# Kernel optimization log

Hardware: AMD Instinct MI355X
Metric: run time of the kernel (lower is better)

## Reference

```python
import math, functools
import jax, jax.numpy as jnp
from jax import lax
import numpy as np

D_MODEL = 1024
BATCH = 8
SEQ = 8192
DEPTH = 2

CTX_LEN = 256
GRID_W = 64
EPS = 1e-6

DA_HEADS = 4
DA_QK = 64
DA_V = 2 * DA_QK
DA_WIDTH = DA_HEADS * DA_V
Q_BLOCK = 128
ROPE_BASE = 10000.0

SSM_HEADS = 8
SSM_P = 64
SSM_WIDTH = SSM_HEADS * SSM_P
SSM_GROUPS = 2
SSM_N = 64
SSM_CONV = 3
SSM_CONV_DIM = SSM_WIDTH + 2 * SSM_GROUPS * SSM_N
SSM_CHUNK = 128

GLA_HEADS = 4
GLA_DK = 64
GLA_DV = 128
GLA_WIDTH = GLA_HEADS * GLA_DV
GLA_RANK = 16
GLA_GATE_NORM = 16.0
GLA_CHUNK = 64

IN_SPLITS = (
    2 * DA_HEADS * DA_QK, 2 * DA_HEADS * DA_QK, DA_WIDTH, DA_WIDTH,
    SSM_WIDTH, SSM_WIDTH, SSM_GROUPS * SSM_N, SSM_GROUPS * SSM_N, 2 * SSM_HEADS,
    GLA_HEADS * GLA_DK, GLA_HEADS * GLA_DK, GLA_WIDTH, GLA_WIDTH, 2 * GLA_RANK,
    D_MODEL, D_MODEL, D_MODEL)
IN_WIDTH = 4 * 512 + 2 * 512 + 2 * 128 + 16 + 2 * 256 + 2 * 512 + 32 + 3 * D_MODEL


def rmsnorm(x, w):
    xf = x.astype(jnp.float32)
    y = xf * lax.rsqrt(jnp.mean(xf * xf, axis=-1, keepdims=True) + EPS)
    return (y * w.astype(jnp.float32)).astype(x.dtype)


def group_rmsnorm(y, w, groups):
    shp = y.shape
    yg = y.reshape(*shp[:-1], groups, shp[-1] // groups)
    return rmsnorm(yg, w.reshape(groups, -1)).reshape(shp)


def split_cols(p, sizes):
    idx = np.cumsum(sizes)[:-1].tolist()
    return jnp.split(p, idx, axis=-1)


def rope_2d_tables(n, dtype):
    rows = n // GRID_W
    row = jnp.repeat(jnp.arange(rows), GRID_W)
    col = jnp.tile(jnp.arange(GRID_W), rows)
    pos = jnp.stack([row, col], axis=-1).astype(jnp.float32)
    nf = DA_QK // 4
    inv = ROPE_BASE ** (-jnp.arange(nf, dtype=jnp.float32) / nf)
    ang = jnp.broadcast_to(pos[:, :, None, None] * inv, (n, 2, 2, nf)).reshape(n, DA_QK)
    return jnp.cos(ang).astype(dtype), jnp.sin(ang).astype(dtype)


def apply_rope_2d(x, cos, sin):
    xr = x.reshape(*x.shape[:-1], 2, 2, DA_QK // 4)
    rot = jnp.stack([-xr[..., 1, :], xr[..., 0, :]], axis=-2).reshape(x.shape)
    return x * cos[:, None, :] + rot * sin[:, None, :]


def depthwise_conv_centred(x, w, b):
    y = lax.conv_general_dilated(x, w[:, None, :].astype(x.dtype), window_strides=(1,), padding='SAME',
                                 dimension_numbers=('NWC', 'WIO', 'NWC'), feature_group_count=x.shape[-1])
    return y + b.astype(x.dtype)


def diff_softmax_attend(q, k, v, lam):
    s = jnp.einsum('bqhd,bkhd->bhqk', q, k).astype(jnp.float32) * (DA_QK ** -0.5)
    pr = jax.nn.softmax(s, axis=-1)
    bsz, _, tq, tk = pr.shape
    pr = pr.reshape(bsz, DA_HEADS, 2, tq, tk)
    wts = pr[:, :, 0] - lam * pr[:, :, 1]
    return jnp.einsum('bhqk,bkhv->bqhv', wts.astype(v.dtype), v)


def da_heads(p):
    bsz, t = p[0].shape[:2]
    q = p[0].reshape(bsz, t, 2 * DA_HEADS, DA_QK)
    k = p[1].reshape(bsz, t, 2 * DA_HEADS, DA_QK)
    v = p[2].reshape(bsz, t, DA_HEADS, DA_V)
    return q, k, v


def da_post(o, z, norm_w, lam_init):
    o = rmsnorm(o, norm_w) * (1.0 - lam_init)
    return o.reshape(*o.shape[:2], DA_WIDTH) * jax.nn.silu(z)


def ssd_chunked(x, dt, bm, cm, h0, a, d_skip):
    f32 = jnp.float32
    bsz, t, nh, p = x.shape
    g, n = bm.shape[2], bm.shape[3]
    hg = nh // g
    L = SSM_CHUNK
    nc = t // L
    xf = x.astype(f32).reshape(bsz, nc, L, g, hg, p)
    dtc = dt.astype(f32).reshape(bsz, nc, L, g, hg)
    bc = bm.astype(f32).reshape(bsz, nc, L, g, n)
    cc = cm.astype(f32).reshape(bsz, nc, L, g, n)
    acs = jnp.cumsum(dtc * a.astype(f32).reshape(g, hg), axis=2)
    tri = jnp.tril(jnp.ones((L, L), dtype=bool))
    seg = acs[:, :, :, None] - acs[:, :, None, :]
    decay = jnp.exp(jnp.where(tri[:, :, None, None], seg, -jnp.inf))
    scores = jnp.einsum('bclgn,bcsgn->bclsg', cc, bc)
    wts = scores[..., None] * decay * dtc[:, :, None]
    y = jnp.einsum('bclsgh,bcsghp->bclghp', wts, xf)
    dte = jnp.exp(acs[:, :, -1:] - acs) * dtc
    states = jnp.einsum('bclgn,bclgh,bclghp->bcghpn', bc, dte, xf)
    chunk_decay = jnp.exp(acs[:, :, -1])

    def step(h, inp):
        st, dec = inp
        return dec[..., None, None] * h + st, h

    h_last, h_starts = lax.scan(step, h0, (jnp.moveaxis(states, 1, 0), jnp.moveaxis(chunk_decay, 1, 0)))
    h_starts = jnp.moveaxis(h_starts, 0, 1)
    y = y + jnp.einsum('bclgn,bcghpn,bclgh->bclghp', cc, h_starts, jnp.exp(acs))
    y = y + d_skip.astype(f32).reshape(g, hg)[:, :, None] * xf
    return y.reshape(bsz, t, nh, p).astype(x.dtype), h_last


def gla_chunked(q, k, v, g, h0):
    f32 = jnp.float32
    bsz, t, nh, dk = q.shape
    dv = v.shape[-1]
    L = GLA_CHUNK
    nc = t // L
    qf = q.astype(f32).reshape(bsz, nc, L, nh, dk) * (dk ** -0.5)
    kf = k.astype(f32).reshape(bsz, nc, L, nh, dk)
    vf = v.astype(f32).reshape(bsz, nc, L, nh, dv)
    gc = jnp.cumsum(g.astype(f32).reshape(bsz, nc, L, nh, dk), axis=2)
    q_dec = qf * jnp.exp(gc)
    k_dec = kf * jnp.exp(-gc)
    tri = jnp.tril(jnp.ones((L, L), dtype=bool))
    att = jnp.where(tri, jnp.einsum('bclhk,bcshk->bchls', q_dec, k_dec), 0.0)
    y = jnp.einsum('bchls,bcshv->bclhv', att, vf)
    g_last = gc[:, :, -1]
    k_end = kf * jnp.exp(g_last[:, :, None] - gc)
    states = jnp.einsum('bclhk,bclhv->bchkv', k_end, vf)

    def step(h, inp):
        st, dec = inp
        return dec[..., None] * h + st, h

    h_last, h_starts = lax.scan(step, h0, (jnp.moveaxis(states, 1, 0), jnp.moveaxis(jnp.exp(g_last), 1, 0)))
    h_starts = jnp.moveaxis(h_starts, 0, 1)
    y = y + jnp.einsum('bclhk,bchkv->bclhv', q_dec, h_starts)
    return y.reshape(bsz, t, nh, dv).astype(v.dtype), h_last


def scan_ctx_then_latent(scan, ctx_in, lat_in, h0, reverse):
    def flip(arrs):
        return tuple(jnp.flip(a, axis=1) for a in arrs)
    if reverse:
        ctx_in, lat_in = flip(ctx_in), flip(lat_in)
    y_ctx, h_ctx = scan(*ctx_in, h0)
    y_lat, _ = scan(*lat_in, h_ctx)
    if reverse:
        y_ctx, y_lat = jnp.flip(y_ctx, axis=1), jnp.flip(y_lat, axis=1)
    return y_ctx, y_lat


def ssm_prep(p, conv_w, conv_b, dt_bias):
    xbc = jax.nn.silu(depthwise_conv_centred(jnp.concatenate([p[4], p[6], p[7]], axis=-1), conv_w, conv_b))
    xs, bm, cm = jnp.split(xbc, [SSM_WIDTH, SSM_WIDTH + SSM_GROUPS * SSM_N], axis=-1)
    bsz, t = xs.shape[:2]
    dt = jax.nn.softplus(p[8].astype(jnp.float32).reshape(bsz, t, 2, SSM_HEADS) + dt_bias.astype(jnp.float32))
    return (xs.reshape(bsz, t, SSM_HEADS, SSM_P), bm.reshape(bsz, t, SSM_GROUPS, SSM_N),
            cm.reshape(bsz, t, SSM_GROUPS, SSM_N), dt)


def ssm_post(y, z, norm_w):
    y = y.reshape(*y.shape[:2], SSM_WIDTH) * jax.nn.silu(z)
    return group_rmsnorm(y, norm_w, SSM_GROUPS)


def gla_prep(p, w_gate, b_gate):
    bsz, t = p[9].shape[:2]
    q = p[9].reshape(bsz, t, GLA_HEADS, GLA_DK)
    k = p[10].reshape(bsz, t, GLA_HEADS, GLA_DK)
    v = p[11].reshape(bsz, t, GLA_HEADS, GLA_DV)
    lr = p[13].reshape(bsz, t, 2, GLA_RANK)
    g = jax.nn.log_sigmoid((jnp.einsum('btdr,drk->btdk', lr, w_gate) + b_gate).astype(jnp.float32)) / GLA_GATE_NORM
    return q, k, v, g.reshape(bsz, t, 2, GLA_HEADS, GLA_DK)


def gla_post(o, z, norm_w):
    o = rmsnorm(o, norm_w)
    return o.reshape(*o.shape[:2], GLA_WIDTH) * jax.nn.silu(z)


def merge_branches(o_da, o_ssm, o_gla, p, w_out_da, w_out_ssm, w_out_gla, w_o):
    u = (jax.nn.sigmoid(p[14]) * (o_da @ w_out_da)
         + jax.nn.sigmoid(p[15]) * (o_ssm @ w_out_ssm)
         + jax.nn.sigmoid(p[16]) * (o_gla @ w_out_gla))
    return u @ w_o


def hybrid_layer(x, cx, c, c_ctx, cos, sin, lam_init, need_ctx,
                 w_mod, b_mod, norm_w, w_in, da_lambda, da_norm_w, w_out_da,
                 conv_w, conv_b, dt_bias, a_log, d_skip, ssm_norm_w, w_out_ssm,
                 gla_w_gate, gla_b_gate, gla_norm_w, w_out_gla, w_o):
    f32 = jnp.float32
    bsz, n = x.shape[:2]
    shift, scale, gate = jnp.split((jax.nn.silu(c) @ w_mod + b_mod)[:, None, :], 3, axis=-1)
    shift_c, scale_c, gate_c = jnp.split(jax.nn.silu(c_ctx) @ w_mod + b_mod, 3, axis=-1)
    h = rmsnorm(x, norm_w) * (1.0 + scale) + shift
    hc = rmsnorm(cx, norm_w) * (1.0 + scale_c) + shift_c
    pl = split_cols(h @ w_in, IN_SPLITS)
    pc = split_cols(hc @ w_in, IN_SPLITS)

    q_l, k_l, v_l = da_heads(pl)
    q_l, k_l = apply_rope_2d(q_l, cos, sin), apply_rope_2d(k_l, cos, sin)
    q_c, k_c, v_c = da_heads(pc)
    lam_f = da_lambda.astype(f32)
    lam = jnp.exp(jnp.sum(lam_f[0] * lam_f[1])) - jnp.exp(jnp.sum(lam_f[2] * lam_f[3])) + lam_init
    k_all = jnp.concatenate([k_c, k_l], axis=1)
    v_all = jnp.concatenate([v_c, v_l], axis=1)
    nb = n // Q_BLOCK
    qb = jnp.swapaxes(q_l.reshape(bsz, nb, Q_BLOCK, 2 * DA_HEADS, DA_QK), 0, 1)
    o = lax.map(lambda qi: diff_softmax_attend(qi, k_all, v_all, lam), qb)
    a_lat = da_post(jnp.swapaxes(o, 0, 1).reshape(bsz, n, DA_HEADS, DA_V), pl[3], da_norm_w, lam_init)

    xs_l, b_l, c_l, dt_l = ssm_prep(pl, conv_w, conv_b, dt_bias)
    xs_c, b_c, c_c, dt_c = ssm_prep(pc, conv_w, conv_b, dt_bias)
    a_neg = -jnp.exp(a_log.astype(f32))
    h0_ssm = jnp.zeros((bsz, SSM_GROUPS, SSM_HEADS // SSM_GROUPS, SSM_P, SSM_N), f32)
    ys_c, ys_l = 0.0, 0.0
    for d in range(2):
        scan = functools.partial(ssd_chunked, a=a_neg[d], d_skip=d_skip[d])
        yc, yl = scan_ctx_then_latent(scan, (xs_c, dt_c[:, :, d], b_c, c_c),
                                      (xs_l, dt_l[:, :, d], b_l, c_l), h0_ssm, d == 1)
# ... rest of the reference not shown
```

## Files before the change

kernel.hip:

```cpp
#include <hip/hip_runtime.h>
#include <hip/hip_cooperative_groups.h>
#include <stdint.h>
#include <stdio.h>
namespace cg = cooperative_groups;

typedef unsigned short bf16;
using bf16x8 = __attribute__((ext_vector_type(8))) short;
using f32x16 = __attribute__((ext_vector_type(16))) float;
using u32x8 = __attribute__((ext_vector_type(8))) unsigned int;
#define DI __device__ __forceinline__
#define MFMA32(a, b, c) __builtin_amdgcn_mfma_f32_32x32x16_bf16((a), (b), (c), 0, 0, 0)

typedef __bf16 hbf16x2 __attribute__((ext_vector_type(2)));
typedef float f32x2 __attribute__((ext_vector_type(2)));
DI uint32_t pack2(float a, float b) { f32x2 v = {a, b}; return __builtin_bit_cast(uint32_t, __builtin_convertvector(v, hbf16x2)); }
DI bf16 f2b(float x) { return (bf16)(pack2(x, x) & 0xffffu); }
DI float blo(uint32_t u) { return __uint_as_float(u << 16); }
DI float bhi(uint32_t u) { return __uint_as_float(u & 0xffff0000u); }
DI float max3f(float a, float b, float c) { float r; asm("v_max3_f32 %0, %1, %2, %3" : "=v"(r) : "v"(a), "v"(b), "v"(c)); return r; }
DI float xhalf_max(float x) {
  const unsigned u = __float_as_uint(x);
  const auto r = __builtin_amdgcn_permlane32_swap(u, u, false, false);
  float m; asm("v_max_f32 %0, %1, %2" : "=v"(m) : "v"(__uint_as_float(r[0])), "v"(__uint_as_float(r[1]))); return m;
}
DI float siluf(float x) { return x / (1.f + __expf(-x)); }
DI float sigmf(float x) { return 1.f / (1.f + __expf(-x)); }

constexpr int NB = 8, SEQ = 8192, CTX = 256, DM = 1024;
constexpr int NL = NB * SEQ;
constexpr int NC = NB * CTX;
constexpr int NT = NL + NC;
constexpr int KEYS = CTX + SEQ;
constexpr int INW = 7984;
constexpr int N1 = 3456, N2 = 1536, N3 = 3072;
constexpr float EPS = 1e-6f;
constexpr float QSCALE = 0.125f * 1.4426950408889634f;

constexpr size_t al256(size_t x) { return (x + 255) & ~(size_t)255; }
constexpr size_t SZ_W1 = (size_t)N1 * 1024 * 2, SZ_W2 = (size_t)N2 * 1024 * 2, SZ_W3 = (size_t)N3 * 1024 * 2;
constexpr size_t SZ_WOUT = (size_t)1024 * 512 * 2, SZ_WO = (size_t)1024 * 1024 * 2;
constexpr size_t LW = SZ_W1 + SZ_W2 + SZ_W3 + 3 * SZ_WOUT + SZ_WO;
constexpr size_t OFF_W = 0;
constexpr size_t OFF_MOD = OFF_W + 2 * LW;
constexpr size_t OFF_ROPE = OFF_MOD + al256((size_t)2 * 9 * 3072 * 4);
constexpr size_t OFF_MISC = OFF_ROPE + (size_t)128 * 16 * 2 * 4;
constexpr size_t OFF_H = OFF_MISC + 256;
constexpr size_t OFF_QA = OFF_H + (size_t)NT * 1024 * 2;
constexpr size_t OFF_KA = OFF_QA + (size_t)NT * 512 * 2;
constexpr size_t OFF_VT = OFF_KA + (size_t)NT * 512 * 2;
constexpr size_t OFF_XBC = OFF_VT + (size_t)NT * 512 * 2;
constexpr size_t OFF_XBC2 = OFF_XBC + (size_t)NT * 768 * 2;
constexpr size_t OFF_GQ = OFF_XBC2 + (size_t)NT * 768 * 2;
constexpr size_t OFF_GK = OFF_GQ + (size_t)NT * 256 * 2;
constexpr size_t OFF_GV = OFF_GK + (size_t)NT * 256 * 2;
constexpr size_t OFF_DTLR = OFF_GV + (size_t)NT * 512 * 2;
constexpr size_t OFF_YSF = OFF_DTLR + (size_t)NT * 48 * 4;
constexpr size_t OFF_YSB = OFF_YSF + (size_t)NT * 512 * 2;
constexpr size_t OFF_YGF = OFF_YSB + (size_t)NT * 512 * 2;
constexpr size_t OFF_YGB = OFF_YGF + (size_t)NT * 512 * 2;
constexpr size_t OFF_CTX1 = OFF_YGB + (size_t)NT * 512 * 2;
constexpr size_t WS_TOTAL = OFF_CTX1 + (size_t)NC * 1024 * 4;
constexpr size_t OFF_Z = OFF_KA;
constexpr size_t OFF_U = OFF_GQ;
static_assert(WS_TOTAL <= ((size_t)1 << 30), "workspace too large");
static_assert((size_t)NT * 1536 * 2 <= OFF_XBC2 - OFF_KA, "Z overlay");
static_assert((size_t)NT * 1024 * 2 <= OFF_DTLR - OFF_GQ, "U overlay");

struct Params {
  const float *x, *c, *ctx, *c_ctx, *w_mod, *b_mod, *norm_w, *w_in, *da_lambda, *da_norm_w, *w_out_da;
  const float *conv_w, *conv_b, *dt_bias, *a_log, *ssm_d, *ssm_norm_w, *w_out_ssm;
  const float *gla_w_gate, *gla_b_gate, *gla_norm_w, *w_out_gla, *w_o, *final_norm_w;
  float* out;
  char* ws;
  int wid, pad_;
};
DI int tid_fresh(const Params& p, const int wid) {
  int t = wid * 64 + (int)__builtin_amdgcn_mbcnt_hi(~0u, __builtin_amdgcn_mbcnt_lo(~0u, 0u));
  asm volatile("" : "+v"(t));
  return t;
}

constexpr int LDS_BYTES = 70 * 1024;

DI int map_w1(int n) {
  if (n < 1536) return n;
  if (n < 2048) return 2048 + (n - 1536);
  if (n < 2304) return 3072 + (n - 2048);
  if (n < 3328) return 3344 + (n - 2304);
  if (n < 3344) return 3328 + (n - 3328);
  if (n < 3376) return 4880 + (n - 3344);
  return -1;
}
DI int map_w2(int n) {
  if (n < 512) return 1536 + n;
  if (n < 1024) return 2560 + (n - 512);
  return 4368 + (n - 1024);
}

DI void tr_tile(const Params& p, const int wid, const float* __restrict__ src, int ldsrc, bf16* __restrict__ dst, int K, int n0, int k0, int mapk, float* tile) {
  const int tid = tid_fresh(p, wid), tx = tid & 63, ty = tid >> 6;
  const int n = n0 + tx;
  int col = n;
  if (mapk == 1) col = map_w1(n); else if (mapk == 2) col = map_w2(n); else if (mapk == 3) col = 4912 + n;
#pragma unroll
  for (int i = 0; i < 16; ++i) {
    int kk = ty + 4 * i;
    tile[kk * 65 + tx] = (col >= 0) ? src[(size_t)(k0 + kk) * ldsrc + col] : 0.f;
  }
  __syncthreads();
#pragma unroll
  for (int i = 0; i < 16; ++i) {
    int nn = ty + 4 * i;
    dst[(size_t)(n0 + nn) * K + k0 + tx] = f2b(tile[tx * 65 + nn]);
  }
  __syncthreads();
}

constexpr int TR_PER_LAYER = 864 + 384 + 768 + 384 + 256;
constexpr int P0_ITEMS = 2 * TR_PER_LAYER + 96 + 1;

DI void phase0(const Params& p, const int wid, char* lds) {
  const int tid = tid_fresh(p, wid);
  float* fl = (float*)lds;
  for (int item = blockIdx.x; item < P0_ITEMS; item += gridDim.x) {
    if (item < 2 * TR_PER_LAYER) {
      const int layer = item / TR_PER_LAYER;
      int j = item % TR_PER_LAYER;
      char* wb = p.ws + OFF_W + (size_t)layer * LW;
      const float* win = p.w_in + (size_t)layer * 1024 * INW;
      if (j < 864) {
        tr_tile(p, wid, win, INW, (bf16*)wb, 1024, (j >> 4) * 64, (j & 15) * 64, 1, fl);
      } else if (j < 1248) {
        j -= 864;
        tr_tile(p, wid, win, INW, (bf16*)(wb + SZ_W1), 1024, (j >> 4) * 64, (j & 15) * 64, 2, fl);
      } else if (j < 2016) {
        j -= 1248;
        tr_tile(p, wid, win, INW, (bf16*)(wb + SZ_W1 + SZ_W2), 1024, (j >> 4) * 64, (j & 15) * 64, 3, fl);
      } else if (j < 2400) {
        j -= 2016;
        const int br = j >> 7, r = j & 127;
        const float* src = (br == 0 ? p.w_out_da : br == 1 ? p.w_out_ssm : p.w_out_gla) + (size_t)layer * 512 * 1024;
        tr_tile(p, wid, src, 1024, (bf16*)(wb + SZ_W1 + SZ_W2 + SZ_W3 + (size_t)br * SZ_WOUT), 512, (r >> 3) * 64, (r & 7) * 64, 0, fl);
      } else {
        j -= 2400;
        tr_tile(p, wid, p.w_o + (size_t)layer * 1024 * 1024, 1024, (bf16*)(wb + SZ_W1 + SZ_W2 + SZ_W3 + 3 * SZ_WOUT), 1024,
                (j >> 4) * 64, (j & 15) * 64, 0, fl);
      }
    } else if (item < 2 * TR_PER_LAYER + 96) {
      const int m = item - 2 * TR_PER_LAYER;
      const int layer = m / 48, nc = (m % 48) * 64;
      float* sc = fl;
      float* red = fl + 9 * 1024;
      for (int idx = tid; idx < 9 * 1024; idx += 256) {
        int j = idx >> 10, k = idx & 1023;
        float v = j < 8 ? p.c[j * 1024 + k] : p.c_ctx[k];
        sc[idx] = v / (1.f + expf(-v));
      }
      __syncthreads();
      const int tx = tid & 63, q = tid >> 6;
      float acc[9];
#pragma unroll
      for (int j = 0; j < 9; ++j) acc[j] = 0.f;
      const float* wm = p.w_mod + (size_t)layer * 1024 * 3072 + nc + tx;
#pragma unroll 4
      for (int k = q * 256; k < q * 256 + 256; ++k) {
        float wv = wm[(size_t)k * 3072];
#pragma unroll
        for (int j = 0; j < 9; ++j) acc[j] = fmaf(sc[j * 1024 + k], wv, acc[j]);
      }
#pragma unroll
      for (int j = 0; j < 9; ++j) red[(q * 9 + j) * 64 + tx] = acc[j];
      __syncthreads();
      float* modv = (float*)(p.ws + OFF_MOD);
      for (int idx = tid; idx < 9 * 64; idx += 256) {
        int j = idx >> 6, t = idx & 63;
        float s = red[(0 * 9 + j) * 64 + t] + red[(1 * 9 + j) * 64 + t] + red[(2 * 9 + j) * 64 + t] + red[(3 * 9 + j) * 64 + t];
        modv[(size_t)(layer * 9 + j) * 3072 + nc + t] = s + p.b_mod[layer * 3072 + nc + t];
      }
      __syncthreads();
    } else {
      float* rope = (float*)(p.ws + OFF_ROPE);
      for (int idx = tid; idx < 2048; idx += 256) {
        int pos = idx >> 4, f = idx & 15;
        float inv = (float)exp(-(double)f / 16.0 * 9.210340371976184);
        float angf = (float)pos * inv;
        double a = (double)angf;
        double r = a - 6.283185307179586477 * rint(a * 0.15915494309189533577);
        double r2 = r * r;
        double ts = r, ss = r, tc = 1.0, cs = 1.0;
#pragma unroll 1
        for (int n = 1; n <= 12; ++n) {
          tc *= -r2 / (double)((2 * n - 1) * (2 * n));
          cs += tc;
          ts *= -r2 / (double)((2 * n) * (2 * n + 1));
          ss += ts;
        }
        rope[idx * 2] = (float)cs;
        rope[idx * 2 + 1] = (float)ss;
      }
      float* misc = (float*)(p.ws + OFF_MISC);
      if (tid < 2) {
        const float* lm = p.da_lambda + tid * 4 * 64;
        float s1 = 0.f, s2 = 0.f;
        for (int i = 0; i < 64; ++i) { s1 += lm[i] * lm[64 + i]; s2 += lm[128 + i] * lm[192 + i]; }
        float lam_init = 0.8f - 0.6f * expf(-0.3f * (float)tid);
        misc[tid] = expf(s1) - expf(s2) + lam_init;
      }
      if (tid < 16) ((unsigned*)(p.ws + OFF_MISC + 64))[tid] = 0u;
    }
  }
}

DI float wave_sum(float v) {
#pragma unroll
  for (int m = 32; m >= 1; m >>= 1) v += __shfl_xor(v, m);
  return v;
}

DI void phase_h(const Params& p, const int wid, int layer, const float* xl, const float* xc, int M) {
  const int tidf = tid_fresh(p, wid); const int lane = tidf & 63, wave = tidf >> 6;
  bf16* h = (bf16*)(p.ws + OFF_H);
  const float* modv = (const float*)(p.ws + OFF_MOD) + (size_t)layer * 9 * 3072;
  const float* nw = p.norm_w + layer * 1024;
  const int stride = gridDim.x * 4;
  for (int row0 = blockIdx.x * 4 + wave; row0 < M; row0 += 2 * stride) {
    float4 v[2][4];
    float ss[2] = {0.f, 0.f};
#pragma unroll
    for (int r = 0; r < 2; ++r) {
      int row = row0 + r * stride;
      if (row >= M) row = row0;
      const float* src = row < NL ? xl + (size_t)row * 1024 : xc + (size_t)(row - NL) * 1024;
#pragma unroll
      for (int i = 0; i < 4; ++i) v[r][i] = *(const float4*)(src + (i * 64 + lane) * 4);
    }
#pragma unroll
    for (int r = 0; r < 2; ++r) {
#pragma unroll
      for (int i = 0; i < 4; ++i) ss[r] += v[r][i].x * v[r][i].x + v[r][i].y * v[r][i].y + v[r][i].z * v[r][i].z + v[r][i].w * v[r][i].w;
      ss[r] = wave_sum(ss[r]);
    }
#pragma unroll
    for (int r = 0; r < 2; ++r) {
      const int row = row0 + r * stride;
      if (row < M) {
        const int j = row < NL ? (row >> 13) : 8;
        const float* shift = modv + j * 3072;
        const float* scale = shift + 1024;
        const float rstd = rsqrtf(ss[r] * (1.f / 1024.f) + EPS);
#pragma unroll
        for (int i = 0; i < 4; ++i) {
          const int c = (i * 64 + lane) * 4;
          float4 w4 = *(const float4*)(nw + c), sc4 = *(const float4*)(scale + c), sh4 = *(const float4*)(shift + c);
          float o0 = v[r][i].x * rstd * w4.x * (1.f + sc4.x) + sh4.x;
          float o1 = v[r][i].y * rstd * w4.y * (1.f + sc4.y) + sh4.y;
          float o2 = v[r][i].z * rstd * w4.z * (1.f + sc4.z) + sh4.z;
          float o3 = v[r][i].w * rstd * w4.w * (1.f + sc4.w) + sh4.w;
          uint2 pk; pk.x = pack2(o0, o1); pk.y = pack2(o2, o3);
          *(uint2*)(h + (size_t)row * 1024 + c) = pk;
        }
      }
    }
  }
}

DI void gemm_main128(const bf16* __restrict__ A, int lda, const bf16* __restrict__ Bt, int ldb, int K,
                     f32x16 (&acc)[2][2], char* lds, const int tid) {
  bf16* As = (bf16*)lds;
  bf16* Bs = As + 128 * 72;
  const int lane = tid & 63, wave = tid >> 6, wm = wave >> 1, wn = wave & 1;
  const int l31 = lane & 31, lh = lane >> 5;
  const uint32_t aoff = (uint32_t)(((tid >> 3) * lda + (tid & 7) * 8) * 2);
  const uint32_t boff = (uint32_t)(((tid >> 3) * ldb + (tid & 7) * 8) * 2);
  const uint32_t soff = (uint32_t)(((tid >> 3) * 72 + (tid & 7) * 8) * 2);
  const char* Ab = (const char*)A;
  const char* Bb = (const char*)Bt;
  char* Asb = (char*)As;
  char* Bsb = (char*)Bs;
  const size_t astep = (size_t)32 * lda * 2, bstep = (size_t)32 * ldb * 2;
  uint4 ra0, ra1, ra2, ra3, rb0, rb1, rb2, rb3;
#define ALD(i, kb) (*(const uint4*)(Ab + ((size_t)(i) * astep + (kb)) + aoff))
#define BLD(i, kb) (*(const uint4*)(Bb + ((size_t)(i) * bstep + (kb)) + boff))
#define LDALL(kb)                                                          \
  ra0 = ALD(0, kb); ra1 = ALD(1, kb); ra2 = ALD(2, kb); ra3 = ALD(3, kb);  \
  rb0 = BLD(0, kb); rb1 = BLD(1, kb); rb2 = BLD(2, kb); rb3 = BLD(3, kb);
#define SST(base, i, val) (*(uint4*)((base) + (i) * (32 * 72 * 2) + soff) = (val))
  LDALL((size_t)0)
#pragma unroll 1
  for (int k0 = 0; k0 < K; k0 += 64) {
    SST(Asb, 0, ra0); SST(Asb, 1, ra1); SST(Asb, 2, ra2); SST(Asb, 3, ra3);
    SST(Bsb, 0, rb0); SST(Bsb, 1, rb1); SST(Bsb, 2, rb2); SST(Bsb, 3, rb3);
    __syncthreads();
    if (k0 + 64 < K) {
      const size_t kb = (size_t)(k0 + 64) * 2;
      LDALL(kb)
    }
    {
      const bf16* ap = As + (wm * 64 + l31) * 72 + lh * 8;
      const bf16* bp = Bs + (wn * 64 + l31) * 72 + lh * 8;
#define LDA_(tm, ks) (*(const bf16x8*)(ap + (tm) * 32 * 72 + (ks) * 16))
#define LDB_(tn, ks) (*(const bf16x8*)(bp + (tn) * 32 * 72 + (ks) * 16))
#define STEP(B0_, B1_, N0_, N1_, ks, more)                                              \
  if (more) { N0_ = LDB_(0, (ks) + 1); N1_ = LDB_(1, (ks) + 1); }                       \
  acc[0][0] = MFMA32(a0, B0_, acc[0][0]); acc[0][1] = MFMA32(a0, B1_, acc[0][1]);       \
  if (more) a0 = LDA_(0, (ks) + 1);                                                     \
  acc[1][0] = MFMA32(a1, B0_, acc[1][0]); acc[1][1] = MFMA32(a1, B1_, acc[1][1]);       \
  if (more) a1 = LDA_(1, (ks) + 1);                                                     \
  __builtin_amdgcn_sched_barrier(0);
      bf16x8 a0 = LDA_(0, 0), a1 = LDA_(1, 0);
      bf16x8 p0 = LDB_(0, 0), p1 = LDB_(1, 0), q0, q1;
      __builtin_amdgcn_sched_barrier(0);
      STEP(p0, p1, q0, q1, 0, true)
      STEP(q0, q1, p0, p1, 1, true)
      STEP(p0, p1, q0, q1, 2, true)
      STEP(q0, q1, p0, p1, 3, false)
#undef LDA_
#undef LDB_
#undef STEP
    }
    __syncthreads();
  }
#undef LDALL
#undef ALD
#undef BLD
#undef SST
}

template <int TM, int WN>
DI void zero_acc(f32x16 (&acc)[TM][WN]) {
#pragma unroll
  for (int a = 0; a < TM; ++a)
#pragma unroll
    for (int b = 0; b < WN; ++b)
#pragma unroll
      for (int i = 0; i < 16; ++i) acc[a][b][i] = 0.f;
}

DI void gemm_main256(const bf16* __restrict__ A, int lda, const bf16* __restrict__ Bt, int ldb, int K,
                     f32x16 (&acc)[4][2], char* lds, const int tid) {
  bf16* As = (bf16*)lds;
  bf16* Bs = As + 256 * 72;
  const int lane = tid & 63, wave = tid >> 6, wm = wave >> 1, wn = wave & 1;
  const int l31 = lane & 31, lh = lane >> 5;
  const uint32_t aoff = (uint32_t)(((tid >> 3) * lda + (tid & 7) * 8) * 2);
  const uint32_t boff = (uint32_t)(((tid >> 3) * ldb + (tid & 7) * 8) * 2);
  const uint32_t soff = (uint32_t)(((tid >> 3) * 72 + (tid & 7) * 8) * 2);
  const char* Ab = (const char*)A;
  const char* Bb = (const char*)Bt;
  char* Asb = (char*)As;
  char* Bsb = (char*)Bs;
  const size_t astep = (size_t)32 * lda * 2, bstep = (size_t)32 * ldb * 2;
  uint4 ra0, ra1, ra2, ra3, ra4, ra5, ra6, ra7, rb0, rb1, rb2, rb3;
#define ALD(i, kb) (*(const uint4*)(Ab + ((size_t)(i) * astep + (kb)) + aoff))
#define BLD(i, kb) (*(const uint4*)(Bb + ((size_t)(i) * bstep + (kb)) + boff))
#define LDALL(kb)                                                                      \
  ra0 = ALD(0, kb); ra1 = ALD(1, kb); ra2 = ALD(2, kb); ra3 = ALD(3, kb);              \
  ra4 = ALD(4, kb); ra5 = ALD(5, kb); ra6 = ALD(6, kb); ra7 = ALD(7, kb);              \
  rb0 = BLD(0, kb); rb1 = BLD(1, kb); rb2 = BLD(2, kb); rb3 = BLD(3, kb);
#define SST(base, i, val) (*(uint4*)((base) + (i) * (32 * 72 * 2) + soff) = (val))
  LDALL((size_t)0)
#pragma unroll 1
  for (int k0 = 0; k0 < K; k0 += 64) {
    SST(Asb, 0, ra0); SST(Asb, 1, ra1); SST(Asb, 2, ra2); SST(Asb, 3, ra3);
    SST(Asb, 4, ra4); SST(Asb, 5, ra5); SST(Asb, 6, ra6); SST(Asb, 7, ra7);
    SST(Bsb, 0, rb0); SST(Bsb, 1, rb1); SST(Bsb, 2, rb2); SST(Bsb, 3, rb3);
    __syncthreads();
    if (k0 + 64 < K) {
      const size_t kb = (size_t)(k0 + 64) * 2;
      LDALL(kb)
    }
    {
      const bf16* ap = As + (wm * 128 + l31) * 72 + lh * 8;
      const bf16* bp = Bs + (wn * 64 + l31) * 72 + lh * 8;
#define LDA_(tm, ks) (*(const bf16x8*)(ap + (tm) * 32 * 72 + (ks) * 16))
#define LDB_(tn, ks) (*(const bf16x8*)(bp + (tn) * 32 * 72 + (ks) * 16))
#define STEP(B0_, B1_, N0_, N1_, ks, more)                                              \
  if (more) { N0_ = LDB_(0, (ks) + 1); N1_ = LDB_(1, (ks) + 1); }                       \
  acc[0][0] = MFMA32(a0, B0_, acc[0][0]); acc[0][1] = MFMA32(a0, B1_, acc[0][1]);       \
  if (more) a0 = LDA_(0, (ks) + 1);                                                     \
  acc[1][0] = MFMA32(a1, B0_, acc[1][0]); acc[1][1] = MFMA32(a1, B1_, acc[1][1]);       \
  if (more) a1 = LDA_(1, (ks) + 1);                                                     \
  acc[2][0] = MFMA32(a2, B0_, acc[2][0]); acc[2][1] = MFMA32(a2, B1_, acc[2][1]);       \
  if (more) a2 = LDA_(2, (ks) + 1);                                                     \
  acc[3][0] = MFMA32(a3, B0_, acc[3][0]); acc[3][1] = MFMA32(a3, B1_, acc[3][1]);       \
  if (more) a3 = LDA_(3, (ks) + 1);                                                     \
  __builtin_amdgcn_sched_barrier(0);
      bf16x8 a0 = LDA_(0, 0), a1 = LDA_(1, 0), a2 = LDA_(2, 0), a3 = LDA_(3, 0);
      bf16x8 p0 = LDB_(0, 0), p1 = LDB_(1, 0), q0, q1;
      __builtin_amdgcn_sched_barrier(0);
      STEP(p0, p1, q0, q1, 0, true)
      STEP(q0, q1, p0, p1, 1, true)
      STEP(p0, p1, q0, q1, 2, true)
      STEP(q0, q1, p0, p1, 3, false)
#undef LDA_
#undef LDB_
#undef STEP
    }
    __syncthreads();
  }
#undef LDALL
#undef ALD
#undef BLD
#undef SST
}

DI bool xcd_tile(int it, int MT, int NTN, int PN, int& mt, int& nt) {
  const int x = blockIdx.x & 7, slot = blockIdx.x >> 3, nslots = gridDim.x >> 3;
  const int MTx = MT >> 3;
  const int lt = slot + it * nslots;
  if (lt >= MTx * NTN) return false;
  const int per_panel = MTx * PN;
  const int pn = lt / per_panel, r = lt - pn * per_panel;
  mt = x * MTx + r / PN;
  nt = pn * PN + r % PN;
  return true;
}

DI void phase_p1(const Params& p, const int wid, int layer, int M, char* lds) {
  const bf16* h = (const bf16*)(p.ws + OFF_H);
  const bf16* W1 = (const bf16*)(p.ws + OFF_W + (size_t)layer * LW);
  const float2* rope = (const float2*)(p.ws + OFF_ROPE);
  bf16* Qa = (bf16*)(p.ws + OFF_QA);
  bf16* Ka = (bf16*)(p.ws + OFF_KA);
  bf16* Vt = (bf16*)(p.ws + OFF_VT);
  bf16* xbc = (bf16*)(p.ws + OFF_XBC);
  bf16* gq = (bf16*)(p.ws + OFF_GQ);
// ... 606 lines not shown
        }
        __builtin_amdgcn_sched_barrier(0);
        {
          const bf16x8 pf = pack8(sv, 1);
          O[c][0] = MFMA32(v0, pf, O[c][0]); O[c][1] = MFMA32(v1, pf, O[c][1]);
          O[c][2] = MFMA32(v2, pf, O[c][2]); O[c][3] = MFMA32(v3, pf, O[c][3]);
        }
        __builtin_amdgcn_sched_barrier(0);
#undef VLD_
      }
    }
    __syncthreads();
  }
  const float lam = ((const float*)(p.ws + OFF_MISC))[layer];
  const float lam_init = layer == 0 ? 0.2f : 0.8f - 0.6f * 0.7408182206817179f;
  const float l1 = lrun[0] + __shfl_xor(lrun[0], 32);
  const float l2 = lrun[1] + __shfl_xor(lrun[1], 32);
  const float i1 = 1.f / l1, i2 = lam / l2;
  float ss = 0.f;
#pragma unroll
  for (int vt = 0; vt < 4; ++vt)
#pragma unroll
    for (int i = 0; i < 16; ++i) {
      float o = O[0][vt][i] * i1 - O[1][vt][i] * i2;
      O[0][vt][i] = o;
      ss += o * o;
    }
  ss += __shfl_xor(ss, 32);
  const float rstd = rsqrtf(ss * (1.f / 128.f) + EPS) * (1.f - lam_init);
  const float* nw = p.da_norm_w + layer * 128;
  bf16* orow = Qa + (size_t)(qrow0 + wave * 32 + l31) * 512 + head * 128;
#pragma unroll
  for (int vt = 0; vt < 4; ++vt)
#pragma unroll
    for (int g = 0; g < 4; ++g) {
      const int v0 = vt * 32 + 8 * g + 4 * lh;
      float4 w4 = *(const float4*)(nw + v0);
      uint2 pk;
      pk.x = pack2(O[0][vt][4 * g] * rstd * w4.x, O[0][vt][4 * g + 1] * rstd * w4.y);
      pk.y = pack2(O[0][vt][4 * g + 2] * rstd * w4.z, O[0][vt][4 * g + 3] * rstd * w4.w);
      *(uint2*)(orow + v0) = pk;
    }
}

DI void phase_mixers(const Params& p, const int wid, int layer, char* lds) {
  __shared__ int s_item;
  const int x = blockIdx.x & 7;
  unsigned* counter = (unsigned*)(p.ws + OFF_MISC + 64) + layer * 8 + x;
  const int total = layer == 0 ? 32 + 256 + 8 : 32 + 256;
  for (;;) {
    if (tid_fresh(p, wid) == 0) s_item = (int)atomicAdd(counter, 1u);
    __syncthreads();
    const int li = s_item;
    __syncthreads();
    if (li >= total) break;
    if (li < 32) {
      const int sid = li * 8 + x;
      if (sid < 128) cscan_item<true>(p, wid, layer, sid, lds);
      else cscan_item<false>(p, wid, layer, sid - 128, lds);
    } else if (li < 288) {
      const int a = li - 32;
      const int bh = x + 8 * (a >> 6), qb = a & 63;
      attn_item(p, wid, layer, bh >> 2, bh & 3, (bh >> 2) * 8192 + qb * 128, KEYS, lds);
    } else {
      const int c = x * 8 + (li - 288);
      const int bh = c >> 1, qb = c & 1;
      attn_item(p, wid, layer, bh >> 2, bh & 3, NL + (bh >> 2) * 256 + qb * 128, 256, lds);
    }
  }
}

DI void phase_z(const Params& p, const int wid, int layer, int M, char* lds) {
  const bf16* h = (const bf16*)(p.ws + OFF_H);
  const bf16* W2 = (const bf16*)(p.ws + OFF_W + (size_t)layer * LW + SZ_W1);
  bf16* Z = (bf16*)(p.ws + OFF_Z);
  const int tidf = tid_fresh(p, wid); const int lane = tidf & 63, wave = tidf >> 6, wm = wave >> 1, wn = wave & 1, l31 = lane & 31, lh = lane >> 5;
  constexpr int NTN = N2 / 128;
  int mt_, nt_;
  for (int it = 0; xcd_tile(it, M / 256, NTN, 12, mt_, nt_); ++it) {
    const int m0 = mt_ * 256, n0 = nt_ * 128;
    f32x16 acc[4][2];
    zero_acc<4, 2>(acc);
    gemm_main256(h + (size_t)m0 * 1024, 1024, W2 + (size_t)n0 * 1024, 1024, 1024, acc, lds, tidf);
#pragma unroll
    for (int tm = 0; tm < 4; ++tm)
#pragma unroll
      for (int tn = 0; tn < 2; ++tn) {
        const int col = n0 + wn * 64 + tn * 32 + l31;
        const int rowb = m0 + wm * 128 + tm * 32 + 4 * lh;
#pragma unroll
        for (int i = 0; i < 16; ++i) {
          const int row = rowb + (i & 3) + 8 * (i >> 2);
          Z[(size_t)row * 1536 + col] = f2b(acc[tm][tn][i]);
        }
      }
  }
}

DI void phase_post(const Params& p, const int wid, int layer, int M) {
  const int tidf = tid_fresh(p, wid); const int lane = tidf & 63, wave = tidf >> 6;
  bf16* Z = (bf16*)(p.ws + OFF_Z);
  const bf16* oda = (const bf16*)(p.ws + OFF_QA);
  const bf16* ysf = (const bf16*)(p.ws + OFF_YSF);
  const bf16* ysb = (const bf16*)(p.ws + OFF_YSB);
  const bf16* ygf = (const bf16*)(p.ws + OFF_YGF);
  const bf16* ygb = (const bf16*)(p.ws + OFF_YGB);
  const float* snw = p.ssm_norm_w + layer * 512;
  const float* gnw = p.gla_norm_w + layer * 128;
  const int c0 = lane * 8;
  for (int row = blockIdx.x * 4 + wave; row < M; row += gridDim.x * 4) {
    bf16* zr = Z + (size_t)row * 1536;
    {
      uint4 o = *(const uint4*)(oda + (size_t)row * 512 + c0);
      uint4 z = *(const uint4*)(zr + c0);
      const uint32_t ou[4] = {o.x, o.y, o.z, o.w}, zu[4] = {z.x, z.y, z.z, z.w};
      uint32_t r[4];
#pragma unroll
      for (int q = 0; q < 4; ++q) r[q] = pack2(blo(ou[q]) * siluf(blo(zu[q])), bhi(ou[q]) * siluf(bhi(zu[q])));
      *(uint4*)(zr + c0) = make_uint4(r[0], r[1], r[2], r[3]);
    }
    {
      uint4 yf = *(const uint4*)(ysf + (size_t)row * 512 + c0), yb = *(const uint4*)(ysb + (size_t)row * 512 + c0);
      uint4 z = *(const uint4*)(zr + 512 + c0);
      const uint32_t fu[4] = {yf.x, yf.y, yf.z, yf.w}, bu[4] = {yb.x, yb.y, yb.z, yb.w}, zu[4] = {z.x, z.y, z.z, z.w};
      float y[8];
      float ss = 0.f;
#pragma unroll
      for (int q = 0; q < 4; ++q) {
        y[2 * q] = (blo(fu[q]) + blo(bu[q])) * siluf(blo(zu[q]));
        y[2 * q + 1] = (bhi(fu[q]) + bhi(bu[q])) * siluf(bhi(zu[q]));
        ss += y[2 * q] * y[2 * q] + y[2 * q + 1] * y[2 * q + 1];
      }
#pragma unroll
      for (int m = 16; m >= 1; m >>= 1) ss += __shfl_xor(ss, m);
      const float rstd = rsqrtf(ss * (1.f / 256.f) + EPS);
      float4 w0 = *(const float4*)(snw + c0), w1 = *(const float4*)(snw + c0 + 4);
      uint32_t r[4];
      r[0] = pack2(y[0] * rstd * w0.x, y[1] * rstd * w0.y); r[1] = pack2(y[2] * rstd * w0.z, y[3] * rstd * w0.w);
      r[2] = pack2(y[4] * rstd * w1.x, y[5] * rstd * w1.y); r[3] = pack2(y[6] * rstd * w1.z, y[7] * rstd * w1.w);
      *(uint4*)(zr + 512 + c0) = make_uint4(r[0], r[1], r[2], r[3]);
    }
    {
      uint4 yf = *(const uint4*)(ygf + (size_t)row * 512 + c0), yb = *(const uint4*)(ygb + (size_t)row * 512 + c0);
      uint4 z = *(const uint4*)(zr + 1024 + c0);
      const uint32_t fu[4] = {yf.x, yf.y, yf.z, yf.w}, bu[4] = {yb.x, yb.y, yb.z, yb.w}, zu[4] = {z.x, z.y, z.z, z.w};
      float y[8];
      float ss = 0.f;
#pragma unroll
      for (int q = 0; q < 4; ++q) {
        y[2 * q] = blo(fu[q]) + blo(bu[q]);
        y[2 * q + 1] = bhi(fu[q]) + bhi(bu[q]);
        ss += y[2 * q] * y[2 * q] + y[2 * q + 1] * y[2 * q + 1];
      }
#pragma unroll
      for (int m = 8; m >= 1; m >>= 1) ss += __shfl_xor(ss, m);
      const float rstd = rsqrtf(ss * (1.f / 128.f) + EPS);
      const int cw = c0 & 127;
      float4 w0 = *(const float4*)(gnw + cw), w1 = *(const float4*)(gnw + cw + 4);
      uint32_t r[4];
      r[0] = pack2(y[0] * rstd * w0.x * siluf(blo(zu[0])), y[1] * rstd * w0.y * siluf(bhi(zu[0])));
      r[1] = pack2(y[2] * rstd * w0.z * siluf(blo(zu[1])), y[3] * rstd * w0.w * siluf(bhi(zu[1])));
      r[2] = pack2(y[4] * rstd * w1.x * siluf(blo(zu[2])), y[5] * rstd * w1.y * siluf(bhi(zu[2])));
      r[3] = pack2(y[6] * rstd * w1.z * siluf(blo(zu[3])), y[7] * rstd * w1.w * siluf(bhi(zu[3])));
      *(uint4*)(zr + 1024 + c0) = make_uint4(r[0], r[1], r[2], r[3]);
    }
  }
}

DI void phase_merge(const Params& p, const int wid, int layer, int M, char* lds) {
  const bf16* h = (const bf16*)(p.ws + OFF_H);
  const bf16* osg = (const bf16*)(p.ws + OFF_Z);
  const char* wb = p.ws + OFF_W + (size_t)layer * LW;
  const bf16* W3 = (const bf16*)(wb + SZ_W1 + SZ_W2);
  const bf16* Wout = (const bf16*)(wb + SZ_W1 + SZ_W2 + SZ_W3);
  bf16* U = (bf16*)(p.ws + OFF_U);
  const int tidf = tid_fresh(p, wid); const int lane = tidf & 63, wave = tidf >> 6, wm = wave >> 1, wn = wave & 1, l31 = lane & 31, lh = lane >> 5;
  constexpr int NTN = 1024 / 128;
  int mt_, nt_;
  for (int it = 0; xcd_tile(it, M / 128, NTN, 8, mt_, nt_); ++it) {
    const int m0 = mt_ * 128, n0 = nt_ * 128;
    f32x16 u[2][2];
    zero_acc<2, 2>(u);
#pragma unroll 1
    for (int br = 0; br < 3; ++br) {
      uint32_t* sgl = (uint32_t*)(lds + 36864) + tidf;
      {
        f32x16 g[2][2];
        zero_acc<2, 2>(g);
        gemm_main128(h + (size_t)m0 * 1024, 1024, W3 + (size_t)(br * 1024 + n0) * 1024, 1024, 1024, g, lds, tidf);
#pragma unroll
        for (int tm = 0; tm < 2; ++tm)
#pragma unroll
          for (int tn = 0; tn < 2; ++tn)
#pragma unroll
            for (int q = 0; q < 8; ++q) sgl[((tm * 2 + tn) * 8 + q) * 256] = pack2(sigmf(g[tm][tn][2 * q]), sigmf(g[tm][tn][2 * q + 1]));
      }
      f32x16 t[2][2];
      zero_acc<2, 2>(t);
      gemm_main128(osg + (size_t)m0 * 1536 + br * 512, 1536, Wout + (size_t)br * 1024 * 512 + (size_t)n0 * 512, 512, 512, t, lds, tidf);
#pragma unroll
      for (int tm = 0; tm < 2; ++tm)
#pragma unroll
        for (int tn = 0; tn < 2; ++tn)
#pragma unroll
          for (int q = 0; q < 8; ++q) {
            const uint32_t sgv = sgl[((tm * 2 + tn) * 8 + q) * 256];
            u[tm][tn][2 * q] = fmaf(blo(sgv), t[tm][tn][2 * q], u[tm][tn][2 * q]);
            u[tm][tn][2 * q + 1] = fmaf(bhi(sgv), t[tm][tn][2 * q + 1], u[tm][tn][2 * q + 1]);
          }
    }
#pragma unroll
    for (int tm = 0; tm < 2; ++tm)
#pragma unroll
      for (int tn = 0; tn < 2; ++tn) {
        const int col = n0 + wn * 64 + tn * 32 + l31;
        const int rowb = m0 + wm * 64 + tm * 32 + 4 * lh;
#pragma unroll
        for (int i = 0; i < 16; ++i) {
          const int row = rowb + (i & 3) + 8 * (i >> 2);
          U[(size_t)row * 1024 + col] = f2b(u[tm][tn][i]);
        }
      }
  }
}

DI void phase_out(const Params& p, const int wid, int layer, int M, const float* xl, const float* xc, float* ol, float* oc, char* lds) {
  const bf16* U = (const bf16*)(p.ws + OFF_U);
  const bf16* Wo = (const bf16*)(p.ws + OFF_W + (size_t)layer * LW + SZ_W1 + SZ_W2 + SZ_W3 + 3 * SZ_WOUT);
  const float* modv = (const float*)(p.ws + OFF_MOD) + (size_t)layer * 9 * 3072;
  const int tidf = tid_fresh(p, wid); const int lane = tidf & 63, wave = tidf >> 6, wm = wave >> 1, wn = wave & 1, l31 = lane & 31, lh = lane >> 5;
  constexpr int NTN = 1024 / 128;
  int mt_, nt_;
  for (int it = 0; xcd_tile(it, M / 256, NTN, 8, mt_, nt_); ++it) {
    const int m0 = mt_ * 256, n0 = nt_ * 128;
    f32x16 acc[4][2];
    zero_acc<4, 2>(acc);
    gemm_main256(U + (size_t)m0 * 1024, 1024, Wo + (size_t)n0 * 1024, 1024, 1024, acc, lds, tidf);
    const bool lat = m0 < NL;
    const int j = lat ? (m0 >> 13) : 8;
    const float* gate = modv + j * 3072 + 2048;
    const float* src = lat ? xl + (size_t)m0 * 1024 : xc + (size_t)(m0 - NL) * 1024;
    float* dst = lat ? ol + (size_t)m0 * 1024 : oc + (size_t)(m0 - NL) * 1024;
    uint32_t eoff = (uint32_t)((wm * 128 + 4 * lh) * 1024 + n0 + wn * 64 + l31);
    asm volatile("" : "+v"(eoff));
    const float* sp = src + eoff;
    float* dp = dst + eoff;
    const float* gp = gate + n0 + wn * 64 + l31;
#pragma unroll
    for (int tm = 0; tm < 4; ++tm)
#pragma unroll
      for (int tn = 0; tn < 2; ++tn) {
        const float gt = gp[tn * 32];
#pragma unroll
        for (int i = 0; i < 16; ++i) {
          const int off = (tm * 32 + (i & 3) + 8 * (i >> 2)) * 1024 + tn * 32;
          dp[off] = sp[off] + gt * acc[tm][tn][i];
        }
        __builtin_amdgcn_sched_barrier(0);
      }
  }
}

DI void phase_final(const Params& p, const int wid) {
  const int tidf = tid_fresh(p, wid); const int lane = tidf & 63, wave = tidf >> 6;
  const int stride = gridDim.x * 4;
  for (int row0 = blockIdx.x * 4 + wave; row0 < NL; row0 += 2 * stride) {
    float4 v[2][4];
    float ss[2] = {0.f, 0.f};
#pragma unroll
    for (int r = 0; r < 2; ++r) {
      int row = row0 + r * stride;
      if (row >= NL) row = row0;
      const float* src = p.out + (size_t)row * 1024;
#pragma unroll
      for (int i = 0; i < 4; ++i) v[r][i] = *(const float4*)(src + (i * 64 + lane) * 4);
    }
#pragma unroll
    for (int r = 0; r < 2; ++r) {
#pragma unroll
      for (int i = 0; i < 4; ++i) ss[r] += v[r][i].x * v[r][i].x + v[r][i].y * v[r][i].y + v[r][i].z * v[r][i].z + v[r][i].w * v[r][i].w;
      ss[r] = wave_sum(ss[r]);
    }
#pragma unroll
    for (int r = 0; r < 2; ++r) {
      const int row = row0 + r * stride;
      if (row < NL) {
        float* dst = p.out + (size_t)row * 1024;
        const float rstd = rsqrtf(ss[r] * (1.f / 1024.f) + EPS);
#pragma unroll
        for (int i = 0; i < 4; ++i) {
          const int c = (i * 64 + lane) * 4;
          float4 w4 = *(const float4*)(p.final_norm_w + c);
          *(float4*)(dst + c) = make_float4(v[r][i].x * rstd * w4.x, v[r][i].y * rstd * w4.y, v[r][i].z * rstd * w4.z, v[r][i].w * rstd * w4.w);
        }
      }
    }
  }
}

__global__ void __launch_bounds__(256, 2) hybrid_trunk_mega(Params p) {
  cg::grid_group grid = cg::this_grid();
  const int wid = __builtin_amdgcn_readfirstlane((int)(threadIdx.x >> 6));
  __shared__ __attribute__((aligned(16))) char lds[LDS_BYTES];
  phase0(p, wid, lds);
  grid.sync();
  float* ctx1 = (float*)(p.ws + OFF_CTX1);
#pragma unroll 1
  for (int layer = 0; layer < 2; ++layer) {
    const float* xl = layer == 0 ? p.x : p.out;
    const float* xc = layer == 0 ? p.ctx : ctx1;
    const int M = layer == 0 ? NT : NL;
    phase_h(p, wid, layer, xl, xc, NT);
    grid.sync();
    phase_p1(p, wid, layer, NT, lds);
    grid.sync();
#ifdef DUP_GEMM
    phase_p1(p, wid, layer, NT, lds);
    grid.sync();
#endif
    phase_conv(p, wid, layer);
    grid.sync();
#ifdef PROBE_SCAN
    for (int it = blockIdx.x; it < 192; it += gridDim.x) { if (it < 64) scan_item<true>(p, wid, layer, it, lds); else scan_item<false>(p, wid, layer, it - 64, lds); }
    grid.sync();
#endif
    phase_mixers(p, wid, layer, lds);
    grid.sync();
    phase_z(p, wid, layer, M, lds);
    grid.sync();
#ifdef DUP_GEMM
    phase_z(p, wid, layer, M, lds);
    grid.sync();
#endif
    phase_post(p, wid, layer, M);
    grid.sync();
    phase_merge(p, wid, layer, M, lds);
    grid.sync();
#ifdef DUP_GEMM
    phase_merge(p, wid, layer, M, lds);
    grid.sync();
#endif
    phase_out(p, wid, layer, M, xl, xc, p.out, ctx1, lds);
    grid.sync();
  }
  phase_final(p, wid);
}

extern "C" void kernel_launch(void* const* d_in, const int* in_sizes, int n_in, void* d_out, int out_size, void* d_ws,
                              size_t ws_size, hipStream_t stream) {
  (void)in_sizes; (void)n_in; (void)out_size;
  static int grid_blocks = 0;
  if (!grid_blocks) {
    int dev = 0, cus = 0, per_cu = 0;
    hipGetDevice(&dev);
    hipDeviceGetAttribute(&cus, hipDeviceAttributeMultiprocessorCount, dev);
    hipOccupancyMaxActiveBlocksPerMultiprocessor(&per_cu, hybrid_trunk_mega, 256, 0);
    (void)per_cu;
    grid_blocks = cus * 2;
  }
  if (ws_size < WS_TOTAL) { fprintf(stderr, "workspace too small: %zu < %zu\n", ws_size, (size_t)WS_TOTAL); return; }
  Params p{};
  const float** f = (const float**)&p;
  for (int i = 0; i < 24; ++i) f[i] = (const float*)d_in[i];
  p.wid = 0; p.pad_ = 0;
  p.out = (float*)d_out;
  p.ws = (char*)d_ws;
  void* args[] = {&p};
  hipError_t e = hipLaunchCooperativeKernel((const void*)hybrid_trunk_mega, dim3(grid_blocks), dim3(256), args, 0, stream);
  if (e != hipSuccess && (grid_blocks & 15) == 0) {
    (void)hipGetLastError();
    grid_blocks >>= 1;
    e = hipLaunchCooperativeKernel((const void*)hybrid_trunk_mega, dim3(grid_blocks), dim3(256), args, 0, stream);
  }
  if (e != hipSuccess) fprintf(stderr, "cooperative launch failed: %s (grid %d)\n", hipGetErrorString(e), grid_blocks);
}
```

Baseline: 11.39 ms.

## Replace cooperative grid.sync with hierarchical per-XCD atomic barrier

Swaps the cooperative-groups grid barrier between phases for a custom two-level barrier. Blocks first arrive on a counter for their own XCD, and the last arriver on each XCD then joins a top-level counter shared across XCDs. Per-XCD block counts are found once at runtime from arrival counters, and spins have a timeout fallback. This aims to cut the cost of the roughly 16 grid-wide syncs, at the risk of subtle memory-ordering bugs and of a spin timeout silently breaking the barrier.

```diff
diff --git a/kernel.hip b/kernel.hip
--- a/kernel.hip
+++ b/kernel.hip
@@ -59,7 +59,8 @@
 constexpr size_t OFF_YGF = OFF_YSB + (size_t)NT * 512 * 2;
 constexpr size_t OFF_YGB = OFF_YGF + (size_t)NT * 512 * 2;
 constexpr size_t OFF_CTX1 = OFF_YGB + (size_t)NT * 512 * 2;
-constexpr size_t WS_TOTAL = OFF_CTX1 + (size_t)NC * 1024 * 4;
+constexpr size_t OFF_BAR = OFF_CTX1 + (size_t)NC * 1024 * 4;
+constexpr size_t WS_TOTAL = OFF_BAR + 16384;
 constexpr size_t OFF_Z = OFF_KA;
 constexpr size_t OFF_U = OFF_GQ;
 static_assert(WS_TOTAL <= ((size_t)1 << 30), "workspace too large");
@@ -116,12 +117,76 @@
   __syncthreads();
 }
 
+#define XB_TMO      128
+#define XB_XCNT(j)  (256  + 64 * (j))
+#define XB_XSUB(j)  (1280 + 64 * (j))
+#define XB_XGEN(j)  (2304 + 64 * (j))
+#define XB_TOP      3328
+#define XB_TOPGEN   3392
+#define XCD_BAR_WORDS 3456
+#define XB_SPIN_CAP (1u << 18)
+#define LAS __attribute__((address_space(3)))
+DI unsigned xb_ld(unsigned* q) { return __hip_atomic_load(q, __ATOMIC_RELAXED, __HIP_MEMORY_SCOPE_AGENT); }
+DI unsigned xb_add(unsigned* q, unsigned v) { return __hip_atomic_fetch_add(q, v, __ATOMIC_RELAXED, __HIP_MEMORY_SCOPE_AGENT); }
+DI unsigned xb_xcc_id() { return (unsigned)__builtin_amdgcn_s_getreg((3 << 11) | 20) & 0xFu; }
+#define XB_SPIN(cond, bar) do { unsigned _sp = 0; while (cond) { __builtin_amdgcn_s_sleep(1); \
+    if ((++_sp & 255u) == 0u) { if (xb_ld(&(bar)[XB_TMO])) break; if (_sp > XB_SPIN_CAP) { atomicAdd(&(bar)[XB_TMO], 1u); break; } } } } while (0)
+struct XcdBarrier { unsigned* bar; unsigned x; volatile LAS unsigned* st; };
+DI XcdBarrier xcd_barrier_post(unsigned* bar, volatile LAS unsigned* st, bool t0) {
+  XcdBarrier b; b.bar = bar; b.x = xb_xcc_id(); b.st = st;
+  if (t0) (void)xb_add(&bar[XB_XCNT(b.x)], 1u);
+  return b;
+}
+DI void xcd_barrier_complete(unsigned* bar, unsigned x, unsigned& nloc, unsigned& nx) {
+  const unsigned G = gridDim.x * gridDim.y * gridDim.z;
+  unsigned sum, cnt, mine, sp = 0u;
+  for (;;) {
+    sum = 0u; cnt = 0u; mine = 0u;
+#pragma unroll
+    for (unsigned j = 0; j < 16; ++j) { const unsigned c = xb_ld(&bar[XB_XCNT(j)]); sum += c; cnt += (c > 0u) ? 1u : 0u; mine = (j == x) ? c : mine; }
+    if (sum == G) break;
+    __builtin_amdgcn_s_sleep(1);
+    if ((++sp & 255u) == 0u) { if (xb_ld(&bar[XB_TMO])) break; if (sp > XB_SPIN_CAP) { atomicAdd(&bar[XB_TMO], 1u); break; } }
+  }
+  nloc = mine > 0u ? mine : 1u; nx = cnt > 0u ? cnt : 1u;
+}
+DI void xcd_barrier(const Params& p, const int wid, volatile LAS unsigned* st) {
+  asm volatile("s_waitcnt vmcnt(0)" ::: "memory");
+  __syncthreads();
+  if (tid_fresh(p, wid) == 0) {
+    unsigned* bar = (unsigned*)(p.ws + OFF_BAR);
+    const unsigned x = xb_xcc_id();
+    __builtin_amdgcn_s_waitcnt(0);
+    unsigned nloc = st[0], nx = st[1];
+    if (nloc == 0u) { xcd_barrier_complete(bar, x, nloc, nx); st[0] = nloc; st[1] = nx; }
+    const unsigned old = xb_add(&bar[XB_XSUB(x)], 1u);
+    const unsigned gen = old / nloc;
+    if (old + 1u == (gen + 1u) * nloc) {
+      __builtin_amdgcn_fence(__ATOMIC_RELEASE, "agent");
+      asm volatile("s_waitcnt vmcnt(0)" ::: "memory");
+      const unsigned og = xb_add(&bar[XB_TOP], 1u);
+      const unsigned tg = og / nx;
+      if (og + 1u == (tg + 1u) * nx) xb_add(&bar[XB_TOPGEN], 1u);
+      else XB_SPIN(xb_ld(&bar[XB_TOPGEN]) == tg, bar);
+      __builtin_amdgcn_fence(__ATOMIC_ACQUIRE, "agent");
+      xb_add(&bar[XB_XGEN(x)], 1u);
+      asm volatile("s_waitcnt vmcnt(0)" ::: "memory");
+    } else {
+      XB_SPIN(xb_ld(&bar[XB_XGEN(x)]) == gen, bar);
+      __builtin_amdgcn_fence(__ATOMIC_ACQUIRE, "agent");
+      asm volatile("s_waitcnt vmcnt(0)" ::: "memory");
+    }
+  }
+  __syncthreads();
+}
+
 constexpr int TR_PER_LAYER = 864 + 384 + 768 + 384 + 256;
 constexpr int P0_ITEMS = 2 * TR_PER_LAYER + 96 + 1;
 
 DI void phase0(const Params& p, const int wid, char* lds) {
   const int tid = tid_fresh(p, wid);
   float* fl = (float*)lds;
+  if (blockIdx.x == 0) for (int i = tid; i < XCD_BAR_WORDS; i += 256) ((unsigned*)(p.ws + OFF_BAR))[i] = 0u;
   for (int item = blockIdx.x; item < P0_ITEMS; item += gridDim.x) {
     if (item < 2 * TR_PER_LAYER) {
       const int layer = item / TR_PER_LAYER;
@@ -1334,8 +1399,11 @@
   cg::grid_group grid = cg::this_grid();
   const int wid = __builtin_amdgcn_readfirstlane((int)(threadIdx.x >> 6));
   __shared__ __attribute__((aligned(16))) char lds[LDS_BYTES];
+  __shared__ uint4 xb_words;
+  if (tid_fresh(p, wid) == 0) xb_words = make_uint4(0u, 0u, 0u, 0u);
   phase0(p, wid, lds);
   grid.sync();
+  if (tid_fresh(p, wid) == 0) (void)xb_add(&((unsigned*)(p.ws + OFF_BAR))[XB_XCNT(xb_xcc_id())], 1u);
   float* ctx1 = (float*)(p.ws + OFF_CTX1);
 #pragma unroll 1
   for (int layer = 0; layer < 2; ++layer) {
@@ -1343,37 +1411,37 @@
     const float* xc = layer == 0 ? p.ctx : ctx1;
     const int M = layer == 0 ? NT : NL;
     phase_h(p, wid, layer, xl, xc, NT);
-    grid.sync();
+    xcd_barrier(p, wid, (volatile LAS unsigned*)&xb_words);
     phase_p1(p, wid, layer, NT, lds);
-    grid.sync();
+    xcd_barrier(p, wid, (volatile LAS unsigned*)&xb_words);
 #ifdef DUP_GEMM
     phase_p1(p, wid, layer, NT, lds);
-    grid.sync();
+    xcd_barrier(p, wid, (volatile LAS unsigned*)&xb_words);
 #endif
     phase_conv(p, wid, layer);
-    grid.sync();
+    xcd_barrier(p, wid, (volatile LAS unsigned*)&xb_words);
 #ifdef PROBE_SCAN
     for (int it = blockIdx.x; it < 192; it += gridDim.x) { if (it < 64) scan_item<true>(p, wid, layer, it, lds); else scan_item<false>(p, wid, layer, it - 64, lds); }
-    grid.sync();
+    xcd_barrier(p, wid, (volatile LAS unsigned*)&xb_words);
 #endif
     phase_mixers(p, wid, layer, lds);
-    grid.sync();
+    xcd_barrier(p, wid, (volatile LAS unsigned*)&xb_words);
     phase_z(p, wid, layer, M, lds);
-    grid.sync();
+    xcd_barrier(p, wid, (volatile LAS unsigned*)&xb_words);
 #ifdef DUP_GEMM
     phase_z(p, wid, layer, M, lds);
-    grid.sync();
+    xcd_barrier(p, wid, (volatile LAS unsigned*)&xb_words);
 #endif
     phase_post(p, wid, layer, M);
-    grid.sync();
+    xcd_barrier(p, wid, (volatile LAS unsigned*)&xb_words);
     phase_merge(p, wid, layer, M, lds);
-    grid.sync();
+    xcd_barrier(p, wid, (volatile LAS unsigned*)&xb_words);
 #ifdef DUP_GEMM
     phase_merge(p, wid, layer, M, lds);
-    grid.sync();
+    xcd_barrier(p, wid, (volatile LAS unsigned*)&xb_words);
 #endif
     phase_out(p, wid, layer, M, xl, xc, p.out, ctx1, lds);
-    grid.sync();
+    xcd_barrier(p, wid, (volatile LAS unsigned*)&xb_words);
   }
   phase_final(p, wid);
 }
```

Measured after the change: 10.97 ms. 3.7% less time.
